# Kernel tuning notes

Hardware: AMD Instinct MI355X
Metric: run time of the kernel (lower is better)

The kernel has to match this reference:

```python
"""Two-layer hybrid decoder trunk (interleaved + parallel token mixers, sandwich RMSNorm).

Layer 0 (even): one combined input projection whose columns are split between
  (A) a short gated convolution mixer  y_A = B * conv3(C * x_c)   (512 channels)
  (B) differential attention, 4 heads, two softmax maps per head  (512 width)
  with outputs concatenated into one output projection.
Layer 1 (odd): (C) sliding-window grouped-query attention (window 128) with learned
  per-head attention sinks, computed in banded 128-blocks.
Every layer: squared-ReLU MLP channel mixer (hidden 4*D_MODEL).
Every sub-layer: x <- x + RMSNorm_post(f(RMSNorm_pre(x))).
Partial rotary (theta=500000, first 16 of 64 head dims) on both attention mixers.

Inputs: x (BATCH, SEQ, D_MODEL) float32, positions (BATCH, SEQ) int32, weights.
Output: (BATCH, SEQ, D_MODEL).
"""
import math
import jax, jax.numpy as jnp
from jax import lax

D_MODEL = 1024
BATCH = 8
SEQ = 4096
DEPTH = 2

HEAD_DIM = 64
ROT_DIM = HEAD_DIM // 4
ROPE_THETA = 500000.0
RMS_EPS = 1e-6
CONV_WIDTH = D_MODEL // 2
CONV_K = 3
DIFF_HEADS = (D_MODEL // 2) // (2 * HEAD_DIM)
DIFF_VDIM = 2 * HEAD_DIM
DIFF_WIDTH = DIFF_HEADS * 2 * HEAD_DIM
DIFF_EPS = 1e-5
QBLK = 128
EVEN_IN = 3 * CONV_WIDTH + 3 * DIFF_WIDTH
SWA_HEADS = D_MODEL // HEAD_DIM
SWA_GROUP = 8
SWA_KV_HEADS = SWA_HEADS // SWA_GROUP
WINDOW = 128
ODD_IN = (SWA_HEADS + 2 * SWA_KV_HEADS) * HEAD_DIM
D_FF = 4 * D_MODEL
N_EVEN = (DEPTH + 1) // 2
N_ODD = DEPTH // 2


def rmsnorm(x, w, eps=RMS_EPS):
    xf = x.astype(jnp.float32)
    xf = xf * lax.rsqrt(jnp.mean(xf * xf, axis=-1, keepdims=True) + eps)
    return (xf * w.astype(jnp.float32)).astype(x.dtype)


def rope_tables(positions):
    inv_freq = ROPE_THETA ** (-jnp.arange(0, ROT_DIM, 2, dtype=jnp.float32) / ROT_DIM)
    ang = positions.astype(jnp.float32)[..., None] * inv_freq
    return jnp.cos(ang), jnp.sin(ang)


def apply_partial_rope(x, cos, sin):
    half = ROT_DIM // 2
    extra = x.ndim - 3
    c = cos.reshape(cos.shape[:2] + (1,) * extra + (half,))
    s = sin.reshape(sin.shape[:2] + (1,) * extra + (half,))
    xr = x[..., :ROT_DIM].astype(jnp.float32)
    x1, x2 = xr[..., :half], xr[..., half:]
    rot = jnp.concatenate([x1 * c - x2 * s, x2 * c + x1 * s], axis=-1)
    return jnp.concatenate([rot.astype(x.dtype), x[..., ROT_DIM:]], axis=-1)


def causal_short_conv(u, w):
    S = u.shape[1]
    up = jnp.pad(u, ((0, 0), (CONV_K - 1, 0), (0, 0)))
    return sum(w[i] * up[:, i:i + S] for i in range(CONV_K))


def diff_attention(q, k, v, lam, subln_w, lam_init):
    B, S, H, _, d = q.shape
    nb = S // QBLK
    scale = d ** -0.5
    qb = jnp.moveaxis(q.reshape(B, nb, QBLK, H, 2, d), 1, 0)
    kpos = jnp.arange(S)

    def one_block(args):
        blk, qblk = args
        s = jnp.einsum('bqhcd,bkhcd->bhcqk', qblk, k,
                       preferred_element_type=jnp.float32) * scale
        qpos = blk * QBLK + jnp.arange(QBLK)
        mask = kpos[None, :] <= qpos[:, None]
        p = jax.nn.softmax(jnp.where(mask, s, -jnp.inf), axis=-1)
        a = p[:, :, 0] - lam[None, None, None, None] * p[:, :, 1]
        return jnp.einsum('bhqk,bkhe->bqhe', a.astype(v.dtype), v)

    o = lax.map(one_block, (jnp.arange(nb), qb))
    o = jnp.moveaxis(o, 0, 1).reshape(B, S, H, 2 * d)
    o = rmsnorm(o, subln_w, DIFF_EPS) * (1.0 - lam_init)
    return o.reshape(B, S, H * 2 * d)


def even_mixer(h, cos, sin, w_in, conv_w, lq1, lk1, lq2, lk2, subln_w, w_out, lam_init):
    B, S, _ = h.shape
    proj = h @ w_in
    c0 = CONV_WIDTH
    gb, gc, xc, q, k, v = jnp.split(
        proj, [c0, 2 * c0, 3 * c0, 3 * c0 + DIFF_WIDTH, 3 * c0 + 2 * DIFF_WIDTH], axis=-1)
    conv_out = gb * causal_short_conv(gc * xc, conv_w)
    q = apply_partial_rope(q.reshape(B, S, DIFF_HEADS, 2, HEAD_DIM), cos, sin)
    k = apply_partial_rope(k.reshape(B, S, DIFF_HEADS, 2, HEAD_DIM), cos, sin)
    v = v.reshape(B, S, DIFF_HEADS, DIFF_VDIM)
    f32 = jnp.float32
    lam = (jnp.exp(jnp.sum(lq1.astype(f32) * lk1.astype(f32)))
           - jnp.exp(jnp.sum(lq2.astype(f32) * lk2.astype(f32))) + lam_init)
    diff_out = diff_attention(q, k, v, lam, subln_w, lam_init)
    return jnp.concatenate([conv_out, diff_out], axis=-1) @ w_out


def band(t, nb):
    B, S, KV, d = t.shape
    tp = jnp.pad(t, ((0, 0), (WINDOW, 0), (0, 0), (0, 0)))
    prev = tp[:, :S].reshape(B, nb, WINDOW, KV, d)
    cur = t.reshape(B, nb, WINDOW, KV, d)
    return jnp.concatenate([prev, cur], axis=2)


def sliding_window_attention(q, k, v, sinks):
    B, S, H, d = q.shape
    nb = S // WINDOW
    qb = q.reshape(B, nb, WINDOW, SWA_KV_HEADS, SWA_GROUP, d)
    kb, vb = band(k, nb), band(v, nb)
    s = jnp.einsum('bnqkgd,bnjkd->bnkgqj', qb, kb,
                   preferred_element_type=jnp.float32) * (d ** -0.5)
    i = jnp.arange(WINDOW)[:, None]
    j = jnp.arange(2 * WINDOW)[None, :]
    dist = i + WINDOW - j
    in_band = (dist >= 0) & (dist < WINDOW)
    key_valid = (jnp.arange(nb)[:, None, None] * WINDOW - WINDOW + j[None]) >= 0
    mask = in_band[None] & key_valid
    s = jnp.where(mask[None, :, None, None], s, -jnp.inf)
    sink = sinks.astype(jnp.float32).reshape(SWA_KV_HEADS, SWA_GROUP)[None, None, :, :, None, None]
    sink = jnp.broadcast_to(sink, s.shape[:-1] + (1,))
    p = jax.nn.softmax(jnp.concatenate([s, sink], axis=-1), axis=-1)[..., :-1]
    o = jnp.einsum('bnkgqj,bnjkd->bnqkgd', p.astype(v.dtype), vb)
    return o.reshape(B, S, H * d)


def odd_mixer(h, cos, sin, w_qkv, b_qkv, sinks, w_o, b_o):
    B, S, _ = h.shape
    proj = h @ w_qkv + b_qkv
    nq = SWA_HEADS * HEAD_DIM
    nk = SWA_KV_HEADS * HEAD_DIM
    q, k, v = jnp.split(proj, [nq, nq + nk], axis=-1)
    q = apply_partial_rope(q.reshape(B, S, SWA_HEADS, HEAD_DIM), cos, sin)
    k = apply_partial_rope(k.reshape(B, S, SWA_KV_HEADS, HEAD_DIM), cos, sin)
    v = v.reshape(B, S, SWA_KV_HEADS, HEAD_DIM)
    return sliding_window_attention(q, k, v, sinks) @ w_o + b_o


def squared_relu_mlp(h, w1, w2):
    return jnp.square(jax.nn.relu(h @ w1)) @ w2


def setup_inputs(seed: int = 0) -> dict:
    key = jax.random.key(seed)
    ks = jax.random.split(key, 24)
    f32 = jnp.float32

    def nrm(k, shape, scale):
        return jax.random.normal(k, shape, f32) * scale

    def gain(k, shape):
        return 1.0 + 0.05 * jax.random.normal(k, shape, f32)

    offset = jax.random.randint(ks[1], (BATCH, 1), 0, SEQ, dtype=jnp.int32)
    positions = offset + jnp.arange(SEQ, dtype=jnp.int32)[None, :]
    return {
        "x": nrm(ks[0], (BATCH, SEQ, D_MODEL), 1.0),
        "positions": positions,
        "norm_pre_mix": gain(ks[2], (DEPTH, D_MODEL)),
        "norm_post_mix": gain(ks[3], (DEPTH, D_MODEL)),
        "norm_pre_mlp": gain(ks[4], (DEPTH, D_MODEL)),
        "norm_post_mlp": gain(ks[5], (DEPTH, D_MODEL)),
        "even_w_in": nrm(ks[6], (N_EVEN, D_MODEL, EVEN_IN), D_MODEL ** -0.5),
        "even_conv_w": nrm(ks[7], (N_EVEN, CONV_K, CONV_WIDTH), CONV_K ** -0.5),
        "even_lambda_q1": nrm(ks[8], (N_EVEN, HEAD_DIM), 0.1),
        "even_lambda_k1": nrm(ks[9], (N_EVEN, HEAD_DIM), 0.1),
        "even_lambda_q2": nrm(ks[10], (N_EVEN, HEAD_DIM), 0.1),
        "even_lambda_k2": nrm(ks[11], (N_EVEN, HEAD_DIM), 0.1),
        "even_subln_w": gain(ks[12], (N_EVEN, DIFF_VDIM)),
        "even_w_out": nrm(ks[13], (N_EVEN, D_MODEL, D_MODEL), D_MODEL ** -0.5),
        "odd_w_qkv": nrm(ks[14], (N_ODD, D_MODEL, ODD_IN), D_MODEL ** -0.5),
        "odd_b_qkv": nrm(ks[15], (N_ODD, ODD_IN), 0.02),
        "odd_sinks": nrm(ks[16], (N_ODD, SWA_HEADS), 0.5),
        "odd_w_o": nrm(ks[17], (N_ODD, D_MODEL, D_MODEL), D_MODEL ** -0.5),
        "odd_b_o": nrm(ks[18], (N_ODD, D_MODEL), 0.02),
        "mlp_w1": nrm(ks[19], (DEPTH, D_MODEL, D_FF), D_MODEL ** -0.5),
        "mlp_w2": nrm(ks[20], (DEPTH, D_FF, D_MODEL), D_FF ** -0.5),
    }


def reference(x, positions, norm_pre_mix, norm_post_mix, norm_pre_mlp, norm_post_mlp,
              even_w_in, even_conv_w, even_lambda_q1, even_lambda_k1, even_lambda_q2,
              even_lambda_k2, even_subln_w, even_w_out, odd_w_qkv, odd_b_qkv, odd_sinks,
              odd_w_o, odd_b_o, mlp_w1, mlp_w2):
    cos, sin = rope_tables(positions)
    for l in range(DEPTH):
        h = rmsnorm(x, norm_pre_mix[l])
        if l % 2 == 0:
            e = l // 2
            lam_init = 0.8 - 0.6 * math.exp(-0.3 * l)
            h = even_mixer(h, cos, sin, even_w_in[e], even_conv_w[e], even_lambda_q1[e],
                           even_lambda_k1[e], even_lambda_q2[e], even_lambda_k2[e],
                           even_subln_w[e], even_w_out[e], lam_init)
        else:
            o = l // 2
            h = odd_mixer(h, cos, sin, odd_w_qkv[o], odd_b_qkv[o], odd_sinks[o],
                          odd_w_o[o], odd_b_o[o])
        x = x + rmsnorm(h, norm_post_mix[l])
        h = squared_relu_mlp(rmsnorm(x, norm_pre_mlp[l]), mlp_w1[l], mlp_w2[l])
        x = x + rmsnorm(h, norm_post_mlp[l])
    return x
```

## Files before the change

### kernel.hip

```cpp
#include <hip/hip_runtime.h>
#include <hip/hip_cooperative_groups.h>
#include <cstdio>
#include <cstdint>
#include <cmath>
namespace cg = cooperative_groups;
namespace pg8 {
#define PG8_LAS __attribute__((address_space(3)))
typedef unsigned short bf16_t;
typedef short bf16x8 __attribute__((ext_vector_type(8)));
typedef float f32x4 __attribute__((ext_vector_type(4)));
typedef unsigned u32x4 __attribute__((ext_vector_type(4)));
constexpr int BM = 256, BK = 64, HALF = 128, HTB = HALF * BK * 2  , STAGE_BYTES = 8 * HTB, NXCD = 8, WGM = 8;

__host__ __device__ __forceinline__ int lds_byte(int r, int c) { const int st = (r >> 4) * 2 + (c >> 5), rr = r & 15, cc = c & 31, ob = rr * 64 + cc * 2; return st * 1024 + (ob ^ (((ob >> 9) & 1) << 5)); }
__host__ __device__ __forceinline__ void stage_rc(int b, int& R, int& C) { const int st = b / 1024, sb = b % 1024, swz = sb ^ (((sb >> 9) & 1) << 5); R = (st >> 1) * 16 + swz / 64; C = (st & 1) * 32 + (swz % 64) / 2; }
__host__ __device__ __forceinline__ int perm32(int rho) { const int n = rho >> 4, i = rho & 15; return 8 * (i >> 2) + 4 * n + (i & 3); }

struct Unit { int pm, pn; };
struct Gemm { const bf16_t* A; const bf16_t* Bt; int M, N, K; };

struct StaticOrder {
    int nM, nN, nwg, G, c;
    __host__ __device__ void init(int M, int N, int G_, int c_) { nM = M / BM; nN = N / BM; nwg = nM * nN; G = G_; c = c_; }
    __host__ __device__ bool next(int i, Unit& u) const {
        const long L = (long)i * G + c; if (L >= nwg) return false;
        int wgid = (int)L; { const int q = nwg / NXCD, r = nwg % NXCD, xcd = wgid % NXCD, off = wgid / NXCD; wgid = (xcd < r ? xcd * (q + 1) : r * (q + 1) + (xcd - r) * q) + off; }
        const int nig = WGM * nN, gid = wgid / nig, fm = gid * WGM, gsz = (nM - fm) < WGM ? (nM - fm) : WGM;
        u.pm = fm + ((wgid % nig) % gsz); u.pn = (wgid % nig) / gsz; return true;
    }
    __device__ __forceinline__ void a_ready(const Unit&) const {}
    __device__ __forceinline__ void done(const Unit&) const {}
};

__device__ __forceinline__ unsigned cvt_pk_bf16(float lo, float hi) { unsigned r; asm volatile("v_cvt_pk_bf16_f32 %0, %1, %2" : "=v"(r) : "v"(lo), "v"(hi)); return r; }
typedef float f32x2 __attribute__((ext_vector_type(2)));
struct RevOrder {
    StaticOrder so; int nrounds;
    __host__ __device__ bool next(int i, Unit& u) const { return i < nrounds && so.next(nrounds - 1 - i, u); }
    __device__ __forceinline__ void a_ready(const Unit&) const {}
    __device__ __forceinline__ void done(const Unit&) const {}
};
template <int MODE> struct EpiX {
    static constexpr bool PERM = true, AFTER_DRAIN = false;
    bf16_t* O; int ldc; const float* bias; const float* cs; int q_lo, q_hi, k_lo, k_hi; float qscale; const float* rs; int blk;
    __device__ __forceinline__ void operator()(const f32x4 (&acc)[2][2][4][2], const Unit& u, int wr, int wc, int fr, int fq) const {
        const int row0 = u.pm * BM + wr * 64 + fr; const int col0 = u.pn * BM + wc * 32 + 8 * fq;
        f32x4 bv[2][2];
#pragma unroll
        for (int bj = 0; bj < 2; ++bj)
#pragma unroll
            for (int n = 0; n < 2; ++n) bv[bj][n] = bias ? *(const f32x4*)(bias + col0 + bj * HALF + 4 * n) : (f32x4){0.f, 0.f, 0.f, 0.f};
        const bool ropelane = (MODE == 2) && ((wc & 1) == 0) && (fq < 2);
#pragma unroll
        for (int ai = 0; ai < 2; ++ai)
#pragma unroll
            for (int m = 0; m < 4; ++m) { const int row = row0 + ai * HALF + m * 16; bf16_t* rowp = blk ? O + ((size_t)u.pm * blk + u.pn) * 65536 + (size_t)(row - u.pm * BM) * 256 + (col0 - u.pn * BM) : O + (size_t)row * ldc + col0;
                const float rsv = rs ? rs[row] : 1.0f;
                f32x4 c01 = (f32x4){1.f, 0.f, 1.f, 0.f}, c23 = (f32x4){1.f, 0.f, 1.f, 0.f};
                if (MODE == 2) { if (ropelane) { const float* cp = cs + (size_t)row * 16 + fq * 8; c01 = *(const f32x4*)cp; c23 = *(const f32x4*)(cp + 4); } }
#pragma unroll
                for (int bj = 0; bj < 2; ++bj) { f32x4 v0 = acc[ai][bj][m][0] * rsv + bv[bj][0], v1 = acc[ai][bj][m][1] * rsv + bv[bj][1];
                    if (MODE == 1) { v0 = __builtin_elementwise_max(v0, (f32x4){0.f, 0.f, 0.f, 0.f}); v1 = __builtin_elementwise_max(v1, (f32x4){0.f, 0.f, 0.f, 0.f}); v0 = v0 * v0; v1 = v1 * v1; }
                    if (MODE == 2) { const int cb = u.pn * BM + bj * HALF + wc * 32; const bool isq = cb >= q_lo && cb < q_hi, isk = cb >= k_lo && cb < k_hi;
                        if (ropelane && (isq || isk)) {
                            f32x4 r0, r1;
                            r0[0] = v0[0] * c01[0] - v0[1] * c01[1]; r0[1] = v0[1] * c01[0] + v0[0] * c01[1];
                            r0[2] = v0[2] * c01[2] - v0[3] * c01[3]; r0[3] = v0[3] * c01[2] + v0[2] * c01[3];
                            r1[0] = v1[0] * c23[0] - v1[1] * c23[1]; r1[1] = v1[1] * c23[0] + v1[0] * c23[1];
                            r1[2] = v1[2] * c23[2] - v1[3] * c23[3]; r1[3] = v1[3] * c23[2] + v1[2] * c23[3];
                            v0 = r0; v1 = r1; }
                        if (isq) { v0 = v0 * qscale; v1 = v1 * qscale; } }
                    u32x4 w; w.x = cvt_pk_bf16(v0[0], v0[1]); w.y = cvt_pk_bf16(v0[2], v0[3]); w.z = cvt_pk_bf16(v1[0], v1[1]); w.w = cvt_pk_bf16(v1[2], v1[3]);
                    *(u32x4*)(rowp + bj * HALF) = w; } }
    }
};
struct EpiU {
    static constexpr bool PERM = true, AFTER_DRAIN = false;
    bf16_t* O; int ldc; const float* rs;
    __device__ __forceinline__ void operator()(const f32x4 (&acc)[2][2][4][2], const Unit& u, int wr, int wc, int fr, int fq) const {
        const int row0 = u.pm * BM + wr * 64 + fr; bf16_t* base = O + 512 + (u.pn - 2) * 128 + wc * 32 + 8 * fq;
#pragma unroll
        for (int ai = 0; ai < 2; ++ai)
#pragma unroll
            for (int m = 0; m < 4; ++m) { const int row = row0 + ai * HALF + m * 16; const float r2 = rs[row] * rs[row];
                const f32x4 p0 = acc[ai][0][m][0] * acc[ai][1][m][0] * r2, p1 = acc[ai][0][m][1] * acc[ai][1][m][1] * r2;
                u32x4 w; w.x = cvt_pk_bf16(p0[0], p0[1]); w.y = cvt_pk_bf16(p0[2], p0[3]); w.z = cvt_pk_bf16(p1[0], p1[1]); w.w = cvt_pk_bf16(p1[2], p1[3]);
                *(u32x4*)(base + (size_t)row * ldc) = w; }
    }
};
struct EpiInProj {
    static constexpr bool PERM = true, AFTER_DRAIN = false;
    EpiX<2> ex; EpiU eu;
    __device__ __forceinline__ void operator()(const f32x4 (&acc)[2][2][4][2], const Unit& u, int wr, int wc, int fr, int fq) const {
        if (u.pn >= 2 && u.pn < 6) eu(acc, u, wr, wc, fr, fq); else ex(acc, u, wr, wc, fr, fq);
    }
};
struct SubsetOrder {
    StaticOrder so; int keep, skip;
    __host__ __device__ bool next(int i, Unit& u) const { if (!so.next(i, u)) return false; if (u.pn >= keep) u.pn += skip; return true; }
    __device__ __forceinline__ void a_ready(const Unit&) const {}
    __device__ __forceinline__ void done(const Unit&) const {}
};
template <class Epi, class Sched, bool ALIGN_EPI = false, bool SP2 = false, bool ABLK = false>
__device__ __forceinline__ void gemm_phase(PG8_LAS unsigned char* lds, const Gemm g, const Sched& S, const Epi& E) {
    int tid_ = threadIdx.x; asm volatile("" : "+v"(tid_));
    const int tid = tid_, wid = __builtin_amdgcn_readfirstlane(tid >> 6), lane = tid & 63, wr = wid >> 2, wc = wid & 3, fr = lane & 15, fq = lane >> 4;
    const int K = g.K, nt = K / BK;
    unsigned voffA[2], voffB[2];
#pragma unroll
    for (int i = 0; i < 2; ++i) { int R, C; stage_rc(tid * 16 + i * 8192, R, C); const int Rb = Epi::PERM ? ((R & ~31) + perm32(R & 31)) : R;
        voffA[i] = (unsigned)(R * (ABLK ? 256 : K) + C) * 2u; voffB[i] = (unsigned)(Rb * K + C) * 2u; }
    const size_t kstep = (size_t)(BK * 2);
    const size_t hstep = (size_t)HALF * K * 2;
    const size_t tstep = 2 * hstep;
    const size_t hstepA = ABLK ? (size_t)HALF * 256 * 2 : hstep;
#define PG8_KA(t) (ABLK ? ((size_t)((t) >> 2) * 131072 + (size_t)(((t) >> 1) & 1) * 256) : (size_t)(t) * kstep)
    const unsigned ldsw = (unsigned)wid * 1024u;
    const int aoff = lds_byte(wr * 64 + fr, fq * 8), boff = lds_byte(wc * 32 + fr, fq * 8);
#define PG8_SA(b, h) (((b) * 2 + (h)) * HTB)
#define PG8_SB(b, h) ((4 + (b) * 2 + (h)) * HTB)
#define PG8_STAGE(bufoff, gbase, voff) do { _Pragma("unroll") for (int _i = 0; _i < 2; ++_i) \
        __builtin_amdgcn_global_load_lds((const unsigned*)((const char*)(gbase) + (voff)[_i]), (PG8_LAS unsigned*)(lds + (bufoff) + ldsw + _i * 8192), 16, 0, 0); } while (0)
#define PG8_LDA(dst, b, h) do { _Pragma("unroll") for (int m = 0; m < 4; ++m) _Pragma("unroll") for (int k = 0; k < 2; ++k) dst[m][k] = *(const PG8_LAS bf16x8*)(lds + PG8_SA(b, h) + aoff + m * 2048 + k * 1024); } while (0)
#define PG8_LDB(dst, b, h) do { _Pragma("unroll") for (int n = 0; n < 2; ++n) _Pragma("unroll") for (int k = 0; k < 2; ++k) dst[n][k] = *(const PG8_LAS bf16x8*)(lds + PG8_SB(b, h) + boff + n * 2048 + k * 1024); } while (0)
#define PG8_MMA(ai, bj, At, Bt) do { __builtin_amdgcn_s_setprio(1); _Pragma("unroll") for (int m = 0; m < 4; ++m) _Pragma("unroll") for (int n = 0; n < 2; ++n) _Pragma("unroll") for (int k = 0; k < 2; ++k) \
        acc[ai][bj][m][n] = __builtin_amdgcn_mfma_f32_16x16x32_bf16(Bt[n][k], At[m][k], acc[ai][bj][m][n], 0, 0, 0); __builtin_amdgcn_s_setprio(0); } while (0)
#define PG8_WAIT_V(n) asm volatile("s_waitcnt vmcnt(" #n ")" ::: "memory")
#define PG8_WAIT_L(n) asm volatile("s_waitcnt lgkmcnt(" #n ")" ::: "memory")
#define PG8_BAR __builtin_amdgcn_s_barrier()
#define PG8_SCHED __builtin_amdgcn_sched_barrier(0)
    Unit cur, nxt; int ui = 0;
    if (!S.next(0, cur)) return;
    f32x4 acc[2][2][4][2];
#pragma unroll
    for (int a = 0; a < 2; ++a)
#pragma unroll
        for (int b = 0; b < 2; ++b)
#pragma unroll
            for (int m = 0; m < 4; ++m)
#pragma unroll
                for (int n = 0; n < 2; ++n) acc[a][b][m][n] = (f32x4){0.f, 0.f, 0.f, 0.f};
    bf16x8 At[4][2], B0[2][2], B1[2][2];
    const char* cA = (const char*)g.A + (size_t)cur.pm * tstep; const char* cB = (const char*)g.Bt + (size_t)cur.pn * tstep;
    S.a_ready(cur);
    if constexpr (SP2) {
        PG8_STAGE(PG8_SB(0, 0), cB, voffB); PG8_STAGE(PG8_SB(0, 1), cB + hstep, voffB); PG8_STAGE(PG8_SA(0, 0), cA, voffA); PG8_STAGE(PG8_SA(0, 1), cA + hstepA, voffA);
        if (wr == 1) PG8_BAR;
        PG8_WAIT_V(2); PG8_BAR;
        PG8_STAGE(PG8_SB(1, 0), cB + kstep, voffB); PG8_STAGE(PG8_SA(1, 0), cA + kstep, voffA); PG8_STAGE(PG8_SB(1, 1), cB + hstep + kstep, voffB);
        PG8_WAIT_V(6); PG8_BAR;
    } else {
        PG8_STAGE(PG8_SB(0, 0), cB, voffB); PG8_STAGE(PG8_SA(0, 0), cA, voffA); PG8_STAGE(PG8_SB(0, 1), cB + hstep, voffB); PG8_STAGE(PG8_SA(0, 1), cA + hstepA, voffA);
        if (wr == 1) PG8_BAR;
        PG8_WAIT_V(4); PG8_BAR;
        PG8_STAGE(PG8_SB(1, 0), cB + kstep, voffB); PG8_STAGE(PG8_SA(1, 0), cA + kstep, voffA); PG8_STAGE(PG8_SB(1, 1), cB + hstep + kstep, voffB);
        PG8_WAIT_V(6); PG8_BAR;
    }
    for (;;) {
        const bool has_next = S.next(ui + 1, nxt);
        const char* nA = has_next ? (const char*)g.A + (size_t)nxt.pm * tstep : cA; const char* nB = has_next ? (const char*)g.Bt + (size_t)nxt.pn * tstep : cB;
        for (int t = 0; t < nt; t += 2) {
            const bool last = (t == nt - 2);
            const char* a1 = cA + PG8_KA(t) + kstep;
            const char* a2 = last ? nA : cA + PG8_KA(t + 2); const char* b2 = last ? nB : cB + (size_t)(t + 2) * kstep;
            const char* a3 = a2 + kstep; const char* b3 = b2 + kstep;
            if (last && has_next) S.a_ready(nxt);
            if constexpr (SP2) {
            PG8_LDB(B0, 0, 0); PG8_LDB(B1, 0, 1); PG8_SCHED; PG8_LDA(At, 0, 0); PG8_STAGE(PG8_SA(1, 1), a1 + hstepA, voffA);
            PG8_WAIT_V(8); PG8_WAIT_L(0); PG8_BAR; PG8_MMA(0, 0, At, B0); PG8_MMA(0, 1, At, B1); PG8_BAR; PG8_SCHED;
            PG8_LDA(At, 0, 1); PG8_STAGE(PG8_SB(0, 0), b2, voffB); PG8_STAGE(PG8_SB(0, 1), b2 + hstep, voffB); PG8_STAGE(PG8_SA(0, 0), a2, voffA);
            PG8_WAIT_V(8); PG8_WAIT_L(0); PG8_BAR; PG8_MMA(1, 0, At, B0); PG8_MMA(1, 1, At, B1); PG8_BAR; PG8_SCHED;
            PG8_LDB(B0, 1, 0); PG8_LDB(B1, 1, 1); PG8_SCHED; PG8_LDA(At, 1, 0); PG8_STAGE(PG8_SA(0, 1), a2 + hstepA, voffA);
            PG8_WAIT_V(8); PG8_WAIT_L(0); PG8_BAR; PG8_MMA(0, 0, At, B0); PG8_MMA(0, 1, At, B1); PG8_BAR; PG8_SCHED;
            PG8_LDA(At, 1, 1); PG8_STAGE(PG8_SB(1, 0), b3, voffB); PG8_STAGE(PG8_SB(1, 1), b3 + hstep, voffB); PG8_STAGE(PG8_SA(1, 0), a3, voffA);
            PG8_WAIT_V(8); PG8_WAIT_L(0); PG8_BAR; PG8_MMA(1, 0, At, B0); PG8_MMA(1, 1, At, B1); PG8_BAR; PG8_SCHED;
            } else {
            PG8_LDB(B0, 0, 0); PG8_SCHED; PG8_LDA(At, 0, 0); PG8_STAGE(PG8_SA(1, 1), a1 + hstepA, voffA);
            PG8_WAIT_L(8); PG8_BAR; PG8_WAIT_L(0); PG8_MMA(0, 0, At, B0); PG8_BAR; PG8_SCHED;
            PG8_LDB(B1, 0, 1); PG8_STAGE(PG8_SB(0, 0), b2, voffB);
            PG8_BAR; PG8_WAIT_L(0); PG8_MMA(0, 1, At, B1); PG8_BAR;
            PG8_LDA(At, 0, 1); PG8_STAGE(PG8_SA(0, 0), a2, voffA);
            PG8_BAR; PG8_WAIT_L(0); PG8_MMA(1, 0, At, B0); PG8_BAR; PG8_SCHED;
// ... 206 lines not shown
    GAPB(o[0]=__builtin_amdgcn_mfma_f32_32x32x16_bf16(PAF(3),VFR(3),o[0],0,0,0), C1,8); \
    GAPB(o[1]=__builtin_amdgcn_mfma_f32_32x32x16_bf16(PAF(3),VFR(7),o[1],0,0,0), C1,12); \
    }while(0)
  int t=1;
  #undef CMASK
  #define CMASK(P0,P1,t) do{}while(0)
  for(;t+5<NT;t+=2){
    STEP(pB0,pB1,pA0,pA1,t,true,true,true);     WAIT_BAR(2); RESC(); ROT();
    STEP(pA0,pA1,pB0,pB1,t+1,true,true,true);   WAIT_BAR(2); RESC(); ROT();
  }
  #undef CMASK
  #define CMASK(P0,P1,t) do{int jb_=(t)-(NT-4); if(jb_>=0)cmask(P0,P1,jb_,qrel,hi);}while(0)
  #define ENDW(tt) do{ if((tt)+3<NT){WAIT_BAR(2);} else if((tt)+2<NT){WAIT_BAR(1);} else {WAIT_BAR(0);} }while(0)
  for(;t+1<NT;t+=2){
    STEP(pB0,pB1,pA0,pA1,t,(t+3<NT),(t+1<NT),(t+1<NT));       ENDW(t);   RESC(); ROT();
    STEP(pA0,pA1,pB0,pB1,t+1,(t+4<NT),(t+2<NT),(t+2<NT));     ENDW(t+1); RESC(); ROT();
  }
  STEP(pB0,pB1,pA0,pA1,NT-1,false,false,false); RESC();
  { float sacc=pB0[0]+pB0[1]; _Pragma("unroll") for(int r=2;r<16;++r)sacc+=pB0[r]; _Pragma("unroll") for(int r=0;r<16;++r)sacc+=pB1[r]; l_reg+=sacc;
    pw0=(u32x4){PKW(pB0,0),PKW(pB0,2),PKW(pB0,4),PKW(pB0,6)};pw1=(u32x4){PKW(pB0,8),PKW(pB0,10),PKW(pB0,12),PKW(pB0,14)};pw2=(u32x4){PKW(pB1,0),PKW(pB1,2),PKW(pB1,4),PKW(pB1,6)};pw3=(u32x4){PKW(pB1,8),PKW(pB1,10),PKW(pB1,12),PKW(pB1,14)};
    SBAR(); pv(o,vb0+sl_cur,PAF(0),PAF(1),PAF(2),PAF(3)); }
  #undef PKW
  #undef PAF
  #undef VFR
  #undef PIN
  #undef MX3
  #undef GAPA
  #undef GAPB
  #undef EX
  #undef VRD
  #undef KRD
  #undef STEP
  #undef ENDW
  {auto rr=__builtin_amdgcn_permlane32_swap(__float_as_uint(l_reg),__float_as_uint(l_reg),false,false);l_reg=__uint_as_float(rr[0])+__uint_as_float(rr[1]);}
  if(hi==0)wsf[32+r32]=l_reg;asm volatile("s_waitcnt lgkmcnt(0)":::"memory");
  float rli[16];
  #pragma unroll
  for(int r=0;r<16;++r)rli[r]=__builtin_amdgcn_rcpf(wsf[32+crow(r,hi)]);
  bf16*Ow=O+(rowbase+q0+wid*QBLK)*PO;
  { bf16*stg=(bf16*)(shm+LDS_OST)+wid*2048;
    #pragma unroll
    for(int r=0;r<16;++r){const int orow=crow(r,hi);
      #pragma unroll
      for(int d0=0;d0<2;++d0)stg[orow*64+d0*32+r32]=__float2bfloat16(o[d0][r]*rli[r]);}
    asm volatile("s_waitcnt lgkmcnt(0)":::"memory");
    #pragma unroll
    for(int i=0;i<4;++i){const int row=i*8+(lane>>3),ch=lane&7; const u32x4 v=*(const u32x4*)(stg+row*64+ch*8); ATTN_STORE16(Ow+(long)row*PO+ch*8,v);} }
  asm volatile("s_waitcnt lgkmcnt(0)\n\ts_barrier":::"memory");
  #undef DMA_K
  #undef DMA_V
  #undef CMASK
  #undef START
  #undef RESC
  #undef ROT
}
constexpr int ATTN_LDS_BYTES=LDS_BYTES;
#undef SBAR
#undef WAIT_BAR
}
#define GAS __attribute__((address_space(1)))
#define LAS __attribute__((address_space(3)))
typedef unsigned short bf16;
typedef unsigned v4u __attribute__((ext_vector_type(4)));
typedef unsigned v2u __attribute__((ext_vector_type(2)));
typedef float f32x4 __attribute__((ext_vector_type(4)));
typedef float f32x16 __attribute__((ext_vector_type(16)));
typedef short bf16x8 __attribute__((ext_vector_type(8)));
#define LDS_WAIT() asm volatile("s_waitcnt lgkmcnt(0)" ::: "memory")

constexpr int NWAVES = 8;
constexpr int BATCH = 8, SEQ = 4096, DMODEL = 1024, FF = 4096;
constexpr int M = BATCH * SEQ;
constexpr int EVEN_IN = 3072, ODD_IN = 1280;
constexpr float C2 = 0.125f * 1.4426950408889634f;
constexpr float LOG2E = 1.4426950408889634f;
constexpr float RMS_EPS = 1e-6f, DIFF_EPS = 1e-5f;
constexpr float LAM_INIT0 = 0.2f;

constexpr size_t MiB = 1u << 20;
constexpr int RING_BYTES = 131072;
constexpr int LDS_BYTES = 147456;
constexpr size_t WS_WIN = 2 * MiB, WS_WOUT = 8 * MiB, WS_WQKV = 10 * MiB, WS_WO = 13 * MiB, WS_W1 = 16 * MiB  , WS_W2 = 32 * MiB  ;
constexpr size_t WS_CS = 48 * MiB  , WS_BQKV = 50 * MiB, WS_RS = 51 * MiB  ;
constexpr size_t WS_BAR = 0;
constexpr int MISC_OFF = RING_BYTES + 320;
constexpr size_t WS_XN = 64 * MiB;
constexpr size_t WS_A2 = 448 * MiB;
constexpr size_t WS_H = 128 * MiB;
constexpr size_t WS_PROJ = 192 * MiB;
constexpr size_t WS_ATT = 384 * MiB;
constexpr size_t WS_HF = 192 * MiB;
constexpr size_t WS_END = 512 * MiB;


struct Args {
    const float* x; const int* pos;
    const float *npre_mix, *npost_mix, *npre_mlp, *npost_mlp;
    const float *w_in, *conv_w, *lq1, *lk1, *lq2, *lk2, *subln, *w_out;
    const float *w_qkv, *b_qkv, *sinks, *w_o, *b_o, *w1, *w2;
    float* out; unsigned char* ws;
    float inv_freq[8];
};

__device__ __forceinline__ float wave_sum(float v) {
#pragma unroll
    for (int o = 1; o < 64; o <<= 1) v += __shfl_xor(v, o);
    return v;
}
__device__ __forceinline__ unsigned f2bf(float f) { unsigned u = __builtin_bit_cast(unsigned, f); return (u + 0x7fffu + ((u >> 16) & 1u)) >> 16; }
__device__ __forceinline__ unsigned pk2(float lo, float hi) { return f2bf(lo) | (f2bf(hi) << 16); }
__device__ __forceinline__ float bflo(unsigned w) { return __builtin_bit_cast(float, w << 16); }
__device__ __forceinline__ float bfhi(unsigned w) { return __builtin_bit_cast(float, w & 0xffff0000u); }
__device__ __forceinline__ int mapcol(int n) { const int hl = n & 63; return hl < 16 ? (n & ~63) + (hl >> 1) + 8 * (hl & 1) : n; }

__device__ __forceinline__ void p0_transpose_item(const float* W, int K, int N, bf16* WT, LAS float* scr, int item, int lane, int perm_lo, int perm_hi, const float* g) {
    const int nblk = N / 32, kb = item / nblk, nb = item % nblk, k0 = 64 * kb, n0 = 32 * nb;
    int ncol = n0 + (lane & 31); if (ncol >= perm_lo && ncol < perm_hi) ncol = mapcol(ncol);
    if (perm_lo == 1536 && ncol >= 512 && ncol < 1536) { const int w_ = (ncol - 512) & 255, tt_ = (ncol - 512) >> 8; ncol = (w_ < 128 ? 512 : 1024 - 128) + 128 * tt_ + w_; }
    float wv[32];
#pragma unroll
    for (int i = 0; i < 32; ++i) { const int kk = 2 * i + (lane >> 5); wv[i] = __builtin_nontemporal_load(W + (size_t)(k0 + kk) * N + ncol); }
    if (g) {
#pragma unroll
        for (int i = 0; i < 32; ++i) { const int kk = 2 * i + (lane >> 5); wv[i] *= g[k0 + kk]; } }
#pragma unroll
    for (int i = 0; i < 32; ++i) { const int kk = 2 * i + (lane >> 5); scr[kk * 33 + (lane & 31)] = wv[i]; }
    LDS_WAIT(); asm volatile("" ::: "memory");
    const int c = lane & 7;
#pragma unroll
    for (int j = 0; j < 4; ++j) { const int n = (lane >> 3) + 8 * j; const LAS float* s = scr + (8 * c) * 33 + n;
        v4u o; o.x = pk2(s[0 * 33], s[1 * 33]); o.y = pk2(s[2 * 33], s[3 * 33]); o.z = pk2(s[4 * 33], s[5 * 33]); o.w = pk2(s[6 * 33], s[7 * 33]);
        *(GAS v4u*)(WT + (size_t)(n0 + n) * K + k0 + 8 * c) = o; }
    LDS_WAIT(); asm volatile("" ::: "memory");
}

__device__ __forceinline__ void unpack8(const v4u w, float (&f)[8]) { f[0] = bflo(w.x); f[1] = bfhi(w.x); f[2] = bflo(w.y); f[3] = bfhi(w.y); f[4] = bflo(w.z); f[5] = bfhi(w.z); f[6] = bflo(w.w); f[7] = bfhi(w.w); }
template <int RPI> __device__ __forceinline__ void x_rows_to_bf16(const float* x, bf16* XB, float* rsp, int row0, int lane) {
    f32x4 v[RPI][4];
#pragma unroll
    for (int r = 0; r < RPI; ++r) { const GAS f32x4* xr = (const GAS f32x4*)(x + (size_t)(row0 + r) * DMODEL) + lane;
#pragma unroll
        for (int j = 0; j < 4; ++j) v[r][j] = __builtin_nontemporal_load(xr + 64 * j); }
    float s[RPI];
#pragma unroll
    for (int r = 0; r < RPI; ++r) { s[r] = 0.f; GAS unsigned long long* o8 = (GAS unsigned long long*)(XB + (size_t)(row0 + r) * DMODEL) + lane;
#pragma unroll
        for (int j = 0; j < 4; ++j) { s[r] += (v[r][j].x * v[r][j].x + v[r][j].y * v[r][j].y) + (v[r][j].z * v[r][j].z + v[r][j].w * v[r][j].w);
            o8[64 * j] = (unsigned long long)pk2(v[r][j].x, v[r][j].y) | ((unsigned long long)pk2(v[r][j].z, v[r][j].w) << 32); } }
#pragma unroll
    for (int o = 1; o < 64; o <<= 1)
#pragma unroll
        for (int r = 0; r < RPI; ++r) s[r] += __shfl_xor(s[r], o);
#pragma unroll
    for (int r = 0; r < RPI; ++r) if (lane == r) rsp[row0 + r] = 1.f / sqrtf(s[r] * (1.f / DMODEL) + RMS_EPS);
}

template <int RPI> __device__ __forceinline__ void nr_pass(int gw, int NGW, int lane_, const bf16* H, bf16* XB, const float* wpost, float* rsout, float* outf) {
    int lane = lane_; asm volatile("" : "+v"(lane));
    f32x4 wp[2][2];
#pragma unroll
    for (int j = 0; j < 2; ++j)
#pragma unroll
        for (int e = 0; e < 2; ++e) wp[j][e] = *(const f32x4*)(wpost + 8 * lane + 512 * j + 4 * e);
    for (int row0 = gw * RPI; row0 < M; row0 += NGW * RPI) {
        v4u hw[RPI][2], xw[RPI][2];
#pragma unroll
// ... 185 lines not shown
    unsigned* bar; unsigned x;
    volatile LAS unsigned* st;
};

__device__ __forceinline__ XcdBarrier xcd_barrier_post(unsigned* bar, volatile LAS unsigned* st) {
    XcdBarrier b; b.bar = bar; b.x = xb_xcc_id(); b.st = st;
    if (threadIdx.x == 0) (void)xb_add(&bar[XB_XCNT(b.x)], 1u);
    return b;
}
__device__ __forceinline__ void xcd_barrier_complete(unsigned* bar, unsigned x, unsigned& nloc, unsigned& nx) {
    const unsigned G = gridDim.x * gridDim.y * gridDim.z;
    unsigned sum, cnt, mine, sp = 0u;
    for (;;) {
        sum = 0u; cnt = 0u; mine = 0u;
#pragma unroll
        for (unsigned j = 0; j < 16; ++j) { const unsigned c = xb_ld(&bar[XB_XCNT(j)]); sum += c; cnt += (c > 0u) ? 1u : 0u; mine = (j == x) ? c : mine; }
        if (sum == G) break;
        __builtin_amdgcn_s_sleep(1);
        if ((++sp & 255u) == 0u) { if (xb_ld(&bar[XB_TMO])) break; if (sp > XB_SPIN_CAP) { atomicAdd(&bar[XB_TMO], 1u); break; } }
    }
    nloc = mine > 0u ? mine : 1u; nx = cnt > 0u ? cnt : 1u;
}

__device__ __forceinline__ void xcd_barrier(const XcdBarrier& b) {
    asm volatile("s_waitcnt vmcnt(0)" ::: "memory");
    __syncthreads();
    if (threadIdx.x == 0) {
        unsigned* bar = b.bar;
        __builtin_amdgcn_s_waitcnt(0);
        unsigned nloc = b.st[0], nx = b.st[1];
        if (nloc == 0u) { xcd_barrier_complete(bar, b.x, nloc, nx); b.st[0] = nloc; b.st[1] = nx; }
        const unsigned old = xb_add(&bar[XB_XSUB(b.x)], 1u);
        const unsigned gen = old / nloc;
        if (old + 1u == (gen + 1u) * nloc) {
            __builtin_amdgcn_fence(__ATOMIC_RELEASE, "agent");
            asm volatile("s_waitcnt vmcnt(0)" ::: "memory");
            const unsigned og = xb_add(&bar[XB_TOP], 1u);
            const unsigned tg = og / nx;
            if (og + 1u == (tg + 1u) * nx) xb_add(&bar[XB_TOPGEN], 1u);
            else XB_SPIN(xb_ld(&bar[XB_TOPGEN]) == tg, bar);
            __builtin_amdgcn_fence(__ATOMIC_ACQUIRE, "agent");
            xb_add(&bar[XB_XGEN(b.x)], 1u);
            asm volatile("s_waitcnt vmcnt(0)" ::: "memory");
        } else {
            XB_SPIN(xb_ld(&bar[XB_XGEN(b.x)]) == gen, bar);
            __builtin_amdgcn_fence(__ATOMIC_ACQUIRE, "agent");
            asm volatile("s_waitcnt vmcnt(0)" ::: "memory");
        }
    }
    __syncthreads();
}
__global__ void __launch_bounds__(NWAVES * 64, 2) fwd_kernel(Args a) {
    extern __shared__ __attribute__((aligned(16))) unsigned char lds_raw[];
    cg::grid_group grid = cg::this_grid();
    LAS unsigned char* lds = (LAS unsigned char*)lds_raw;
    const int tid = threadIdx.x, lane = tid & 63, wave = __builtin_amdgcn_readfirstlane(tid >> 6);
    const int G = gridDim.x, bx = blockIdx.x, vcu = (G % 8 == 0) ? (bx % 8) * (G / 8) + bx / 8 : bx;
    const int gw = vcu * NWAVES + wave, NGW = G * NWAVES;
    unsigned char* ws = a.ws;
    bf16* Win_t = (bf16*)(ws + WS_WIN); bf16* Wout_t = (bf16*)(ws + WS_WOUT); bf16* Wqkv_t = (bf16*)(ws + WS_WQKV); bf16* Wo_t = (bf16*)(ws + WS_WO);
    bf16* W1_t = (bf16*)(ws + WS_W1); bf16* W2_t = (bf16*)(ws + WS_W2);
    float* cs = (float*)(ws + WS_CS); float* bqkv_p = (float*)(ws + WS_BQKV);
    bf16* XB = (bf16*)(ws + WS_XN); bf16* A2 = (bf16*)(ws + WS_A2); bf16* H = (bf16*)(ws + WS_H); float* RS = (float*)(ws + WS_RS); bf16* PROJ = (bf16*)(ws + WS_PROJ); bf16* ATT = (bf16*)(ws + WS_ATT); bf16* HF = (bf16*)(ws + WS_HF);

    unsigned* barw = (unsigned*)(ws + WS_BAR);
    volatile LAS unsigned* MISC = (volatile LAS unsigned*)(lds + MISC_OFF);
    if (tid < 32) MISC[tid] = 0u;
    if (bx == 0) for (int i = tid; i < XCD_BAR_WORDS; i += NWAVES * 64) barw[i] = 0u;
    {
        LAS float* scr = (LAS float*)(lds + wave * 16384);
        constexpr int I_IN = 16 * 96, I_SQ = 16 * 32, I_QKV = 16 * 40, I_W1 = 16 * 128, I_W2 = 64 * 32;
        constexpr int NITEMS = I_IN + I_SQ + I_QKV + I_SQ + I_W1 + I_W2;
        for (int it = gw; it < NITEMS; it += NGW) {
            int r = it;
            if (r < I_IN) { p0_transpose_item(a.w_in, 1024, EVEN_IN, Win_t, scr, r, lane, 1536, 2560, a.npre_mix); continue; } r -= I_IN;
            if (r < I_SQ) { p0_transpose_item(a.w_out, 1024, 1024, Wout_t, scr, r, lane, 0, 0, nullptr); continue; } r -= I_SQ;
            if (r < I_QKV) { p0_transpose_item(a.w_qkv, 1024, ODD_IN, Wqkv_t, scr, r, lane, 0, 1152, a.npre_mix + 1024); continue; } r -= I_QKV;
            if (r < I_SQ) { p0_transpose_item(a.w_o, 1024, 1024, Wo_t, scr, r, lane, 0, 0, nullptr); continue; } r -= I_SQ;
            if (r < I_W1) { p0_transpose_item(a.w1, 1024, FF, W1_t, scr, r, lane, 0, 0, a.npre_mlp); continue; } r -= I_W1;
            p0_transpose_item(a.w2, FF, 1024, W2_t, scr, r, lane, 0, 0, nullptr);
        }
        const int gtid = vcu * (NWAVES * 64) + tid, nthr = G * NWAVES * 64;
        for (int i = gtid; i < ODD_IN; i += nthr) bqkv_p[i] = a.b_qkv[i < 1152 ? mapcol(i) : i];
        for (int row = gtid; row < M; row += nthr) { const float pf = (float)a.pos[row];
#pragma unroll
            for (int i = 0; i < 8; ++i) { const float ang = pf * a.inv_freq[i]; const double t = (double)ang * 0.15915494309189535; const float fr = (float)(t - floor(t));
                cs[(size_t)row * 16 + 2 * i] = __builtin_amdgcn_cosf(fr); cs[(size_t)row * 16 + 2 * i + 1] = __builtin_amdgcn_sinf(fr); } }
        for (int m = gw * 4; m < M; m += NGW * 4) x_rows_to_bf16<4>(a.x, XB, RS, m, lane);
    }
    grid.sync();
    const XcdBarrier bar = xcd_barrier_post(barw, MISC + 8);
#define GRID_BAR() xcd_barrier(bar)

    {
        pg8::Gemm g{XB, Win_t, M, EVEN_IN, 1024};
        pg8::StaticOrder S; S.init(M, EVEN_IN, G, bx);
        pg8::EpiInProj E{{PROJ, EVEN_IN, nullptr, cs, 1536, 2048, 2048, 2560, C2, RS, 0}, {PROJ, EVEN_IN, RS}};
        pg8::gemm_phase<pg8::EpiInProj, pg8::StaticOrder, true, true>(lds, g, S, E);
    }
    GRID_BAR();
    {
        for (int p = vcu; p < BATCH * 16 * 8; p += G) {
            const int bvh = p >> 3, s = p & 7, b = bvh >> 4, vh = bvh & 15, h = vh >> 2, c = (vh >> 1) & 1, half = vh & 1;
            const attn_body::bf16* Q = (const attn_body::bf16*)PROJ + 1536 + (h * 2 + c) * 64;
            const attn_body::bf16* K = (const attn_body::bf16*)PROJ + 2048 + (h * 2 + c) * 64;
            const attn_body::bf16* V = (const attn_body::bf16*)PROJ + 2560 + h * 128 + half * 64;
            attn_body::bf16* O = (attn_body::bf16*)ATT + vh * 64;
            attn_body::attn_unit<8>(b, 15 - s, Q, K, V, O, (char*)lds_raw);
            attn_body::attn_unit<8>(b, s, Q, K, V, O, (char*)lds_raw);
        }
    }
    GRID_BAR();
    {
        const float s1 = wave_sum(a.lq1[lane] * a.lk1[lane]), s2 = wave_sum(a.lq2[lane] * a.lk2[lane]);
        const float lam = expf(s1) - expf(s2) + LAM_INIT0;
        mix_pass(gw, NGW, lane, PROJ, ATT, A2, a.conv_w, a.subln, lam);
    }
    GRID_BAR();
    {
        pg8::Gemm g{A2, Wout_t, M, 1024, 1024}; pg8::StaticOrder S; S.init(M, 1024, G, bx);
        pg8::EpiX<0> E{H, 1024, nullptr, nullptr, 0, 0, 0, 0, 1.f, nullptr, 0};
        pg8::gemm_phase<pg8::EpiX<0>, pg8::StaticOrder, true, true>(lds, g, S, E);
    }
    GRID_BAR();
    nr_pass<4>(gw, NGW, lane, H, XB, a.npost_mix, RS, nullptr);
    GRID_BAR();
#define MLP_PHASES(l) \
    {     \
        pg8::Gemm g{XB, W1_t + (size_t)(l) * 1024 * FF, M, FF, 1024}; pg8::StaticOrder S; S.init(M, FF, G, bx); \
        pg8::EpiX<1> E{HF, FF, nullptr, nullptr, 0, 0, 0, 0, 1.f, RS, 16}; \
        pg8::gemm_phase<pg8::EpiX<1>, pg8::StaticOrder, true, true>(lds, g, S, E); \
    } \
    GRID_BAR(); \
    {     \
        pg8::Gemm g{HF, W2_t + (size_t)(l) * 1024 * FF, M, 1024, FF}; pg8::RevOrder S; S.so.init(M, 1024, G, bx); S.nrounds = (S.so.nwg + G - 1) / G; \
        pg8::EpiX<0> E{H, 1024, nullptr, nullptr, 0, 0, 0, 0, 1.f, nullptr, 0}; \
        pg8::gemm_phase<pg8::EpiX<0>, pg8::RevOrder, true, true, true>(lds, g, S, E); \
    } \
    GRID_BAR();
    MLP_PHASES(0)
    nr_pass<4>(gw, NGW, lane, H, XB, a.npost_mlp, RS, nullptr);
    GRID_BAR();
    {
        pg8::Gemm g{XB, Wqkv_t, M, ODD_IN, 1024}; pg8::StaticOrder S; S.init(M, ODD_IN, G, bx);
        pg8::EpiX<2> E{PROJ, ODD_IN, bqkv_p, cs, 0, 1024, 1024, 1152, C2, RS, 0};
        pg8::gemm_phase<pg8::EpiX<2>, pg8::StaticOrder, true, true>(lds, g, S, E);
        int nbusy = M / 256 * (ODD_IN / 256) - 2 * G;
        if (nbusy < 0 || nbusy >= G) nbusy = 0;
        if (bx >= nbusy) {
            LAS float* scr = (LAS float*)(lds + wave * 16384);
            constexpr int I_W1 = 16 * 128, I_W2 = 64 * 32;
            for (int it = (bx - nbusy) * NWAVES + wave; it < I_W1 + I_W2; it += (G - nbusy) * NWAVES) {
                if (it < I_W1) p0_transpose_item(a.w1 + (size_t)1024 * FF, 1024, FF, W1_t + (size_t)1024 * FF, scr, it, lane, 0, 0, a.npre_mlp + 1024);
                else p0_transpose_item(a.w2 + (size_t)1024 * FF, FF, 1024, W2_t + (size_t)1024 * FF, scr, it - I_W1, lane, 0, 0, nullptr);
            }
        }
    }
    GRID_BAR();
    swa_phase(vcu, G, lds, PROJ, a.sinks, ATT);
    GRID_BAR();
    {
        pg8::Gemm g{ATT, Wo_t, M, 1024, 1024}; pg8::StaticOrder S; S.init(M, 1024, G, bx);
        pg8::EpiX<0> E{H, 1024, a.b_o, nullptr, 0, 0, 0, 0, 1.f, nullptr, 0};
        pg8::gemm_phase<pg8::EpiX<0>, pg8::StaticOrder, true, true>(lds, g, S, E);
    }
    GRID_BAR();
    nr_pass<4>(gw, NGW, lane, H, XB, a.npost_mix + 1024, RS, nullptr);
    GRID_BAR();
    MLP_PHASES(1)
    nr_pass<4>(gw, NGW, lane, H, XB, a.npost_mlp + 1024, nullptr, a.out);
#undef MLP_PHASES
}

extern "C" void kernel_launch(void* const* d_in, const int* in_sizes, int n_in, void* d_out, int out_size, void* d_ws, size_t ws_size, hipStream_t stream) {
    static int grid_blocks = 0;
    if (grid_blocks == 0) {
        if (n_in != 21 || in_sizes[0] != M * DMODEL || out_size != M * DMODEL || ws_size < WS_END) { fprintf(stderr, "kernel_launch: unexpected problem shape / workspace (n_in %d, ws %zu)\n", n_in, ws_size); grid_blocks = -1; return; }
        int dev = 0, cus = 0, per_cu = 0;
        if (hipGetDevice(&dev) != hipSuccess || hipDeviceGetAttribute(&cus, hipDeviceAttributeMultiprocessorCount, dev) != hipSuccess) { grid_blocks = -1; return; }
        if (hipFuncSetAttribute((const void*)fwd_kernel, hipFuncAttributeMaxDynamicSharedMemorySize, LDS_BYTES) != hipSuccess) { fprintf(stderr, "kernel_launch: hipFuncSetAttribute failed\n"); grid_blocks = -1; return; }
        if (hipOccupancyMaxActiveBlocksPerMultiprocessor(&per_cu, (const void*)fwd_kernel, NWAVES * 64, LDS_BYTES) != hipSuccess || per_cu < 1) { fprintf(stderr, "kernel_launch: occupancy query says %d blocks per CU\n", per_cu); grid_blocks = -1; (void)hipGetLastError(); return; }
        grid_blocks = cus;
    }
    if (grid_blocks < 0) return;
    Args a{};
    a.x = (const float*)d_in[0]; a.pos = (const int*)d_in[1];
    a.npre_mix = (const float*)d_in[2]; a.npost_mix = (const float*)d_in[3]; a.npre_mlp = (const float*)d_in[4]; a.npost_mlp = (const float*)d_in[5];
    a.w_in = (const float*)d_in[6]; a.conv_w = (const float*)d_in[7]; a.lq1 = (const float*)d_in[8]; a.lk1 = (const float*)d_in[9]; a.lq2 = (const float*)d_in[10]; a.lk2 = (const float*)d_in[11];
    a.subln = (const float*)d_in[12]; a.w_out = (const float*)d_in[13]; a.w_qkv = (const float*)d_in[14]; a.b_qkv = (const float*)d_in[15]; a.sinks = (const float*)d_in[16];
    a.w_o = (const float*)d_in[17]; a.b_o = (const float*)d_in[18]; a.w1 = (const float*)d_in[19]; a.w2 = (const float*)d_in[20];
    a.out = (float*)d_out; a.ws = (unsigned char*)d_ws;
    for (int i = 0; i < 8; ++i) a.inv_freq[i] = (float)pow(500000.0, -(double)i / 8.0);
    void* args[] = {&a};
    hipError_t e = hipLaunchCooperativeKernel((const void*)fwd_kernel, dim3(grid_blocks), dim3(NWAVES * 64), args, LDS_BYTES, stream);
    if (e != hipSuccess) fprintf(stderr, "kernel_launch: cooperative launch failed: %s (grid %d)\n", hipGetErrorString(e), grid_blocks);
}
```

Before: 2.037 ms.

## Fuse final post-MLP RMSNorm and residual into W2 GEMM epilogue

Replaces the last MLP down-projection plus separate normalize-and-residual pass with a W2 GEMM whose epilogue computes per-row sum of squares across the four column tiles. Partial sums are exchanged through a global slot buffer and an atomic counter per row panel. Each tile then scales its accumulator, applies the post-norm weight, adds the bf16 residual and writes the final output. This removes one grid barrier and the round trip of the H tensor through memory. The price is a spin-wait between workgroups sharing a row panel, forced by running tiles in lockstep rounds, which risks stalls or deadlock if those tiles are not co-resident.

```diff
diff --git a/kernel.hip b/kernel.hip
--- a/kernel.hip
+++ b/kernel.hip
@@ -98,6 +98,84 @@
 struct SubsetOrder {
     StaticOrder so; int keep, skip;
     __host__ __device__ bool next(int i, Unit& u) const { if (!so.next(i, u)) return false; if (u.pn >= keep) u.pn += skip; return true; }
+    __device__ __forceinline__ void a_ready(const Unit&) const {}
+    __device__ __forceinline__ void done(const Unit&) const {}
+};
+struct PanelSS {
+    float* xbuf;
+    unsigned* cnt;
+    float eps;
+    __device__ __forceinline__ void run(const f32x4 (&v)[2][2][4][2], const Unit& u, int wr, int wc, int fr, int fq, PG8_LAS unsigned char* lds, int wid, int lane) const {
+        PG8_LAS float* P = (PG8_LAS float*)lds;
+        PG8_LAS float* S = (PG8_LAS float*)(lds + 8192);
+#pragma unroll
+        for (int ai = 0; ai < 2; ++ai)
+#pragma unroll
+            for (int m = 0; m < 4; ++m) {
+                float s = 0.f;
+#pragma unroll
+                for (int bj = 0; bj < 2; ++bj)
+#pragma unroll
+                    for (int n = 0; n < 2; ++n) { const f32x4 x = v[ai][bj][m][n]; s += (x[0] * x[0] + x[1] * x[1]) + (x[2] * x[2] + x[3] * x[3]); }
+                s += __shfl_xor(s, 16); s += __shfl_xor(s, 32);
+                if (fq == 0) P[(ai * HALF + wr * 64 + m * 16 + fr) * 4 + wc] = s;
+            }
+        asm volatile("s_waitcnt lgkmcnt(0)" ::: "memory"); __builtin_amdgcn_s_barrier(); asm volatile("" ::: "memory");
+        const int row = wid * 32 + (lane & 31);
+        if (lane < 32) {
+            const float t = (P[row * 4 + 0] + P[row * 4 + 1]) + (P[row * 4 + 2] + P[row * 4 + 3]);
+            __hip_atomic_store(xbuf + ((size_t)(u.pm * BM + row) * 4 + u.pn), t, __ATOMIC_RELAXED, __HIP_MEMORY_SCOPE_AGENT);
+        }
+        asm volatile("s_waitcnt vmcnt(0)" ::: "memory");
+        if (lane == 0) __hip_atomic_fetch_add(cnt + 64 * u.pm, 1u, __ATOMIC_RELAXED, __HIP_MEMORY_SCOPE_AGENT);
+        if (wid == 0) {
+            unsigned sp = 0;
+            for (;;) {
+                if ((unsigned)__builtin_amdgcn_readfirstlane(__hip_atomic_load(cnt + 64 * u.pm, __ATOMIC_RELAXED, __HIP_MEMORY_SCOPE_AGENT)) >= 32u) break;
+                if (++sp > (1u << 22)) break;
+                __builtin_amdgcn_s_sleep(2);
+            }
+            __builtin_amdgcn_fence(__ATOMIC_ACQUIRE, "agent");
+        }
+        asm volatile("s_waitcnt vmcnt(0) lgkmcnt(0)" ::: "memory"); __builtin_amdgcn_s_barrier(); asm volatile("" ::: "memory");
+        if (lane < 32) {
+            const float* slot = xbuf + (size_t)(u.pm * BM + row) * 4; float q = 0.f;
+#pragma unroll
+            for (int t = 0; t < 4; ++t) q += __hip_atomic_load(slot + t, __ATOMIC_RELAXED, __HIP_MEMORY_SCOPE_AGENT);
+            S[row] = 1.0f / sqrtf(q * (1.0f / 1024.0f) + eps);
+        }
+        asm volatile("s_waitcnt lgkmcnt(0)" ::: "memory"); __builtin_amdgcn_s_barrier(); asm volatile("" ::: "memory");
+    }
+};
+struct EpiRmsOut {
+    static constexpr bool PERM = false, AFTER_DRAIN = true;
+    const bf16_t* xb; float* out; const float* wpost; PanelSS st;
+    __device__ __forceinline__ void fused(f32x4 (&acc)[2][2][4][2], const Unit& u, int wr, int wc, int fr, int fq, PG8_LAS unsigned char* lds, int wid, int lane) const {
+        typedef unsigned u32x2v __attribute__((ext_vector_type(2)));
+        const PG8_LAS float* S = (const PG8_LAS float*)(lds + 8192);
+        const int col0 = u.pn * BM + wc * 32 + 4 * fq;
+        st.run(acc, u, wr, wc, fr, fq, lds, wid, lane);
+#pragma unroll
+        for (int ai = 0; ai < 2; ++ai)
+#pragma unroll
+            for (int m = 0; m < 4; ++m) { const int r = ai * HALF + wr * 64 + m * 16 + fr; const float sr = S[r]; const size_t off = (size_t)(u.pm * BM + r) * 1024 + col0;
+                u32x2v xw[2][2];
+#pragma unroll
+                for (int bj = 0; bj < 2; ++bj)
+#pragma unroll
+                    for (int n = 0; n < 2; ++n) xw[bj][n] = *(const u32x2v*)(xb + off + bj * HALF + n * 16);
+#pragma unroll
+                for (int bj = 0; bj < 2; ++bj)
+#pragma unroll
+                    for (int n = 0; n < 2; ++n) { const f32x4 g = *(const f32x4*)(wpost + col0 + bj * HALF + n * 16);
+                        f32x4 x; x[0] = __builtin_bit_cast(float, xw[bj][n].x << 16); x[1] = __builtin_bit_cast(float, xw[bj][n].x & 0xffff0000u); x[2] = __builtin_bit_cast(float, xw[bj][n].y << 16); x[3] = __builtin_bit_cast(float, xw[bj][n].y & 0xffff0000u);
+                        *(f32x4*)(out + off + bj * HALF + n * 16) = x + acc[ai][bj][m][n] * sr * g; }
+                if (m & 1) asm volatile("" ::: "memory"); }
+    }
+};
+struct OneRound {
+    StaticOrder so; int rnd;
+    __device__ __forceinline__ bool next(int i, Unit& u) const { return i == 0 && so.next(rnd, u); }
     __device__ __forceinline__ void a_ready(const Unit&) const {}
     __device__ __forceinline__ void done(const Unit&) const {}
 };
@@ -470,6 +548,8 @@
 constexpr int LDS_BYTES = 147456;
 constexpr size_t WS_WIN = 2 * MiB, WS_WOUT = 8 * MiB, WS_WQKV = 10 * MiB, WS_WO = 13 * MiB, WS_W1 = 16 * MiB  , WS_W2 = 32 * MiB  ;
 constexpr size_t WS_CS = 48 * MiB  , WS_BQKV = 50 * MiB, WS_RS = 51 * MiB  ;
+constexpr size_t WS_CNT = 64 * 1024;
+constexpr size_t WS_SLOT = 52 * MiB;
 constexpr size_t WS_BAR = 0;
 constexpr int MISC_OFF = RING_BYTES + 320;
 constexpr size_t WS_XN = 64 * MiB;
@@ -821,6 +901,7 @@
         }
         const int gtid = vcu * (NWAVES * 64) + tid, nthr = G * NWAVES * 64;
         for (int i = gtid; i < ODD_IN; i += nthr) bqkv_p[i] = a.b_qkv[i < 1152 ? mapcol(i) : i];
+        for (int i = gtid; i < 128 * 64; i += nthr) ((unsigned*)(ws + WS_CNT))[i] = 0u;
         for (int row = gtid; row < M; row += nthr) { const float pf = (float)a.pos[row];
 #pragma unroll
             for (int i = 0; i < 8; ++i) { const float ang = pf * a.inv_freq[i]; const double t = (double)ang * 0.15915494309189535; const float fr = (float)(t - floor(t));
@@ -906,8 +987,19 @@
     GRID_BAR();
     nr_pass<4>(gw, NGW, lane, H, XB, a.npost_mix + 1024, RS, nullptr);
     GRID_BAR();
-    MLP_PHASES(1)
-    nr_pass<4>(gw, NGW, lane, H, XB, a.npost_mlp + 1024, nullptr, a.out);
+    {
+        pg8::Gemm g{XB, W1_t + (size_t)1024 * FF, M, FF, 1024}; pg8::StaticOrder S; S.init(M, FF, G, bx);
+        pg8::EpiX<1> E{HF, FF, nullptr, nullptr, 0, 0, 0, 0, 1.f, RS, 16};
+        pg8::gemm_phase<pg8::EpiX<1>, pg8::StaticOrder, true, true>(lds, g, S, E);
+    }
+    GRID_BAR();
+    for (int rnd = 0; rnd < 2; ++rnd) {
+        pg8::Gemm g{HF, W2_t + (size_t)1024 * FF, M, 1024, FF}; pg8::OneRound S; S.so.init(M, 1024, G, bx); S.rnd = rnd;
+        const pg8::PanelSS st{(float*)(ws + WS_SLOT), (unsigned*)(ws + WS_CNT), RMS_EPS};
+        const pg8::EpiRmsOut E{XB, a.out, a.npost_mlp + 1024, st};
+        pg8::gemm_phase<pg8::EpiRmsOut, pg8::OneRound, false, true, true>(lds, g, S, E);
+        asm volatile("s_waitcnt lgkmcnt(0)" ::: "memory"); __builtin_amdgcn_s_barrier();
+    }
 #undef MLP_PHASES
 }
 
```

Result: no change. 2.018 ms (-0.9%).
